# Kernel optimization log

Hardware: AMD Instinct MI355X
Metric: run time of the kernel (lower is better)

The kernel has to match this reference:

```python
"""Hybrid parallel-branch decoder trunk: DEPTH layers, each with four gated token-mixing branches and a conv-gated MLP.

Per layer (pre-norm residual):
  h = RMSNorm(x)
  one combined input projection h @ W_in, columns partitioned among:
    A  forgetting attention (FoX): softmax(q.k/sqrt(d) + F_t - F_s), F = cumsum(log sigmoid(forget logits)), QK-norm
    B  Griffin recurrent branch: causal conv(4) -> RG-LRU (associative scan) * gelu(gate branch)
    C  stick-breaking attention: A[t,s] = sigmoid(z_ts) * prod_{s<j<t} (1 - sigmoid(z_tj)), strictly causal
    M  cross-attention into 256 memory tokens (4 heads, QK-norm)
    G  four per-channel merge gates
  each branch -> its own (W_i -> D_MODEL) projection; mixed = sum_i sigmoid(G_i) * branch_i
  x += mixed @ W_out
  x += W_down( silu(causal_conv3(RMSNorm(x) @ W_gate)) * (RMSNorm(x) @ W_val) )

Inputs:  x (BATCH, SEQ, D_MODEL) float32, mem (BATCH, 256, D_MODEL) float32, per-layer parameters stacked on a leading DEPTH axis.
Output:  (BATCH, SEQ, D_MODEL).
"""
import jax, jax.numpy as jnp
from jax import lax

D_MODEL = 1024
BATCH = 2
SEQ = 8192
DEPTH = 4

N_MEM = 256
HEAD_DIM = 64
FOX_HEADS = D_MODEL // HEAD_DIM
FOX_W = FOX_HEADS * HEAD_DIM
SB_HEADS = D_MODEL // HEAD_DIM
SB_W = SB_HEADS * HEAD_DIM
LRU_W = D_MODEL
LRU_BLOCKS = D_MODEL // HEAD_DIM
LRU_BW = LRU_W // LRU_BLOCKS
LRU_CONV = 4
LRU_C = 8.0
MEM_HEADS = 4
MEM_HD = D_MODEL // MEM_HEADS
MEM_W = MEM_HEADS * MEM_HD
N_BRANCH = 4
BRANCH_W = D_MODEL
D_FF = ((8 * D_MODEL // 3 + 255) // 256) * 256
FFN_CONV = 3
Q_BLOCK = 128
EPS = 1e-6
N_IN = 3 * FOX_W + FOX_HEADS + 2 * LRU_W + 3 * SB_W + MEM_W + N_BRANCH * D_MODEL


def _column_slices():
    widths = (("fox_q", FOX_W), ("fox_k", FOX_W), ("fox_v", FOX_W), ("fox_f", FOX_HEADS),
              ("lru_x", LRU_W), ("lru_g", LRU_W),
              ("sb_q", SB_W), ("sb_k", SB_W), ("sb_v", SB_W),
              ("mem_q", MEM_W), ("gates", N_BRANCH * D_MODEL))
    out, start = {}, 0
    for name, w in widths:
        out[name] = (start, start + w)
        start += w
    return out


def _rms(x, g):
    x32 = x.astype(jnp.float32)
    y = x32 * lax.rsqrt(jnp.mean(x32 * x32, axis=-1, keepdims=True) + EPS)
    return (y * g.astype(jnp.float32)).astype(x.dtype)


def _causal_dwconv(x, w, b):
    k, s = w.shape[0], x.shape[1]
    xp = jnp.pad(x, ((0, 0), (k - 1, 0), (0, 0)))
    out = b
    for i in range(k):
        out = out + xp[:, i:i + s] * w[i]
    return out


def _heads(t, n):
    b, s, _ = t.shape
    return t.reshape(b, s, n, -1).transpose(0, 2, 1, 3)


def _merge_heads(t):
    b, h, s, d = t.shape
    return t.transpose(0, 2, 1, 3).reshape(b, s, h * d)


def _fox_attention(q, k, v, log_f):
    b, h, s, d = q.shape
    nb = s // Q_BLOCK
    scale = d ** -0.5
    cum_f = jnp.cumsum(log_f, axis=-1)
    q_blk = q.reshape(b, h, nb, Q_BLOCK, d).transpose(2, 0, 1, 3, 4)
    f_blk = cum_f.reshape(b, h, nb, Q_BLOCK).transpose(2, 0, 1, 3)
    k_pos = jnp.arange(s)

    def block(args):
        qi, fi, bi = args
        q_pos = bi * Q_BLOCK + jnp.arange(Q_BLOCK)
        logits = jnp.einsum('bhqd,bhkd->bhqk', qi, k) * scale + (fi[..., :, None] - cum_f[..., None, :])
        logits = jnp.where(k_pos[None, :] <= q_pos[:, None], logits, -jnp.inf)
        p = jax.nn.softmax(logits, axis=-1)
        return jnp.einsum('bhqk,bhkd->bhqd', p, v)

    out = lax.map(block, (q_blk, f_blk, jnp.arange(nb)))
    return out.transpose(1, 2, 0, 3, 4).reshape(b, h, s, d)


def _stick_breaking_attention(q, k, v):
    b, h, s, d = q.shape
    nb = s // Q_BLOCK
    scale = d ** -0.5
    q_blk = q.reshape(b, h, nb, Q_BLOCK, d).transpose(2, 0, 1, 3, 4)
    k_pos = jnp.arange(s)

    def block(args):
        qi, bi = args
        q_pos = bi * Q_BLOCK + jnp.arange(Q_BLOCK)
        causal = k_pos[None, :] < q_pos[:, None]
        z = jnp.einsum('bhqd,bhkd->bhqk', qi, k) * scale
        log_1m_beta = jnp.where(causal, jax.nn.log_sigmoid(-z), 0.0)
        excl = lax.cumsum(log_1m_beta, axis=3, reverse=True) - log_1m_beta
        weights = jnp.where(causal, jnp.exp(jax.nn.log_sigmoid(z) + excl), 0.0)
        return jnp.einsum('bhqk,bhkd->bhqd', weights, v)

    out = lax.map(block, (q_blk, jnp.arange(nb)))
    return out.transpose(1, 2, 0, 3, 4).reshape(b, h, s, d)


def _mem_attention(q, k, v):
    scale = q.shape[-1] ** -0.5
    p = jax.nn.softmax(jnp.einsum('bhsd,bhmd->bhsm', q, k) * scale, axis=-1)
    return jnp.einsum('bhsm,bhmd->bhsd', p, v)


def _rg_lru_branch(x, gate, conv_w, conv_b, w_a, b_a, w_x, b_x, lam):
    b, s, w = x.shape
    xc = _causal_dwconv(x, conv_w, conv_b).astype(jnp.float32)
    xg = xc.reshape(b, s, LRU_BLOCKS, LRU_BW)
    r = jax.nn.sigmoid(jnp.einsum('bsnd,nde->bsne', xg, w_a).reshape(b, s, w) + b_a)
    i = jax.nn.sigmoid(jnp.einsum('bsnd,nde->bsne', xg, w_x).reshape(b, s, w) + b_x)
    log_a = -LRU_C * r * jax.nn.softplus(-lam)
    a = jnp.exp(log_a)
    u = jnp.sqrt(-jnp.expm1(2.0 * log_a)) * (i * xc)

    def combine(c1, c2):
        a1, h1 = c1
        a2, h2 = c2
        return a1 * a2, a2 * h1 + h2

    _, hs = lax.associative_scan(combine, (a, u), axis=1)
    return hs * jax.nn.gelu(gate.astype(jnp.float32))


def setup_inputs(seed: int = 0) -> dict:
    key = jax.random.key(seed)
    ks = jax.random.split(key, 32)
    f32 = jnp.float32

    def nrm(k, shape, scale):
        return jax.random.normal(k, shape, f32) * scale

    def gain(k, shape):
        return 1.0 + 0.02 * jax.random.normal(k, shape, f32)

    res_scale = (2 * DEPTH) ** -0.5
    u = jax.random.uniform(ks[12], (DEPTH, LRU_W), f32, 0.9, 0.999)
    sig = u ** (1.0 / LRU_C)
    lru_lambda = jnp.log(sig) - jnp.log1p(-sig)
    return {
        "x": nrm(ks[0], (BATCH, SEQ, D_MODEL), 1.0),
        "mem": nrm(ks[1], (BATCH, N_MEM, D_MODEL), 1.0),
        "attn_norm_g": gain(ks[2], (DEPTH, D_MODEL)),
        "mem_norm_g": gain(ks[3], (DEPTH, D_MODEL)),
        "w_in": nrm(ks[4], (DEPTH, D_MODEL, N_IN), D_MODEL ** -0.5),
        "b_forget": jax.random.uniform(ks[5], (DEPTH, FOX_HEADS), f32, 2.0, 6.0),
        "fox_q_norm_g": gain(ks[6], (DEPTH, HEAD_DIM)),
        "fox_k_norm_g": gain(ks[7], (DEPTH, HEAD_DIM)),
        "lru_conv_w": nrm(ks[8], (DEPTH, LRU_CONV, LRU_W), LRU_CONV ** -0.5),
        "lru_conv_b": nrm(ks[9], (DEPTH, LRU_W), 0.01),
        "lru_w_a": nrm(ks[10], (DEPTH, LRU_BLOCKS, LRU_BW, LRU_BW), LRU_BW ** -0.5),
        "lru_b_a": nrm(ks[11], (DEPTH, LRU_W), 0.01),
        "lru_w_x": nrm(ks[13], (DEPTH, LRU_BLOCKS, LRU_BW, LRU_BW), LRU_BW ** -0.5),
        "lru_b_x": nrm(ks[14], (DEPTH, LRU_W), 0.01),
        "lru_lambda": lru_lambda,
        "w_mem_kv": nrm(ks[15], (DEPTH, D_MODEL, 2 * MEM_W), D_MODEL ** -0.5),
        "mem_q_norm_g": gain(ks[16], (DEPTH, MEM_HD)),
        "mem_k_norm_g": gain(ks[17], (DEPTH, MEM_HD)),
        "b_gate": nrm(ks[18], (DEPTH, N_BRANCH, D_MODEL), 0.01),
        "w_branch": nrm(ks[19], (DEPTH, N_BRANCH, BRANCH_W, D_MODEL), BRANCH_W ** -0.5),
        "w_out": nrm(ks[20], (DEPTH, D_MODEL, D_MODEL), D_MODEL ** -0.5 * res_scale),
        "ffn_norm_g": gain(ks[21], (DEPTH, D_MODEL)),
        "w_up": nrm(ks[22], (DEPTH, D_MODEL, 2 * D_FF), D_MODEL ** -0.5),
        "ffn_conv_w": nrm(ks[23], (DEPTH, FFN_CONV, D_FF), FFN_CONV ** -0.5),
        "ffn_conv_b": nrm(ks[24], (DEPTH, D_FF), 0.01),
        "w_down": nrm(ks[25], (DEPTH, D_FF, D_MODEL), D_FF ** -0.5 * res_scale),
    }


def reference(x, mem, attn_norm_g, mem_norm_g, w_in, b_forget, fox_q_norm_g, fox_k_norm_g,
              lru_conv_w, lru_conv_b, lru_w_a, lru_b_a, lru_w_x, lru_b_x, lru_lambda,
              w_mem_kv, mem_q_norm_g, mem_k_norm_g, b_gate, w_branch, w_out,
              ffn_norm_g, w_up, ffn_conv_w, ffn_conv_b, w_down):
    f32 = jnp.float32
    cols = _column_slices()
    b, s, _ = x.shape
    for l in range(DEPTH):
        h = _rms(x, attn_norm_g[l])
        w_l = w_in[l]

        def proj(name):
            lo, hi = cols[name]
            return h @ w_l[:, lo:hi]

        fq = _rms(_heads(proj("fox_q"), FOX_HEADS), fox_q_norm_g[l]).astype(f32)
        fk = _rms(_heads(proj("fox_k"), FOX_HEADS), fox_k_norm_g[l]).astype(f32)
        fv = _heads(proj("fox_v"), FOX_HEADS).astype(f32)
        log_f = jax.nn.log_sigmoid(proj("fox_f").astype(f32) + b_forget[l]).transpose(0, 2, 1)
        y_fox = _merge_heads(_fox_attention(fq, fk, fv, log_f))

        y_lru = _rg_lru_branch(proj("lru_x"), proj("lru_g"), lru_conv_w[l], lru_conv_b[l],
                               lru_w_a[l], lru_b_a[l], lru_w_x[l], lru_b_x[l], lru_lambda[l])

        sq = _heads(proj("sb_q"), SB_HEADS).astype(f32)
        sk = _heads(proj("sb_k"), SB_HEADS).astype(f32)
        sv = _heads(proj("sb_v"), SB_HEADS).astype(f32)
        y_sb = _merge_heads(_stick_breaking_attention(sq, sk, sv))

        mem_n = _rms(mem, mem_norm_g[l])
        w_kv = w_mem_kv[l]
        mk = _rms(_heads(mem_n @ w_kv[:, :MEM_W], MEM_HEADS), mem_k_norm_g[l]).astype(f32)
        mv = _heads(mem_n @ w_kv[:, MEM_W:], MEM_HEADS).astype(f32)
        mq = _rms(_heads(proj("mem_q"), MEM_HEADS), mem_q_norm_g[l]).astype(f32)
        y_mem = _merge_heads(_mem_attention(mq, mk, mv))

        branches = jnp.stack([y_fox, y_lru, y_sb, y_mem], axis=2).astype(x.dtype)
        gates = jax.nn.sigmoid(proj("gates").reshape(b, s, N_BRANCH, D_MODEL) + b_gate[l])
        projected = jnp.einsum('bsnc,ncd->bsnd', branches, w_branch[l])
        mixed = jnp.sum(gates * projected, axis=2)
        x = x + mixed @ w_out[l]

        h2 = _rms(x, ffn_norm_g[l])
        w_u = w_up[l]
        gate_pre = _causal_dwconv(h2 @ w_u[:, :D_FF], ffn_conv_w[l], ffn_conv_b[l])
        val = h2 @ w_u[:, D_FF:]
        x = x + (jax.nn.silu(gate_pre) * val) @ w_down[l]
    return x
```

## Files before the change

### kernel.hip

```cpp
#include <hip/hip_runtime.h>
#include <cstdio>
#include <cstdint>
#include <hip/hip_cooperative_groups.h>

typedef unsigned short bf16_t;
constexpr int BATCH = 2, SEQ = 8192, DM = 1024, DEPTH = 4, T = BATCH * SEQ;
constexpr int NMEM = 256, NIN = 13328, DFF = 2816;
constexpr float EPS = 1e-6f;
constexpr float LOG2E = 1.4426950408889634f;
constexpr float C2 = 0.125f * LOG2E;
constexpr float SB_THR = -104.0f;

__device__ __forceinline__ float bf2f(bf16_t b) { return __uint_as_float(((unsigned)b) << 16); }
__device__ __forceinline__ bf16_t f2bf(float f) { unsigned u = __float_as_uint(f); return (bf16_t)((u + 0x7fffu + ((u >> 16) & 1u)) >> 16); }
__device__ __forceinline__ float bfr(float f) { return bf2f(f2bf(f)); }
__device__ __forceinline__ float wave_sum(float v) {
#pragma unroll
    for (int o = 1; o < 64; o <<= 1) v += __shfl_xor(v, o);
    return v;
}
__device__ __forceinline__ float softplusf(float x) { return fmaxf(x, 0.f) + log1pf(__expf(-fabsf(x))); }
__device__ __forceinline__ float logsigmoidf(float x) { return -softplusf(-x); }
__device__ __forceinline__ float sigmoidf_(float x) { return 1.f / (1.f + __expf(-x)); }
__device__ __forceinline__ float gelu_tanh(float x) { const float u = 0.7978845608028654f * (x + 0.044715f * x * x * x); return 0.5f * x * (1.f + tanhf(u)); }
// ... 861 lines not shown
                    for (int n = 0; n < 2; ++n) *(f32x4*)(rowp + bj * 128 + n * 16) = acc[ai][bj][m][n]; }
    } };
struct EpiResid { static constexpr bool PERM = false, AFTER_DRAIN = false; const float* base; float* out;
    __device__ __forceinline__ void operator()(const AccT& acc, const pg8::Unit& u, int wr, int wc, int fr, int fq) const {
        const int row0 = u.pm * 256 + wr * 64 + fr, col0 = u.pn * 256 + wc * 32 + 4 * fq;
#pragma unroll
        for (int ai = 0; ai < 2; ++ai)
#pragma unroll
            for (int m = 0; m < 4; ++m) { const size_t off = (size_t)(row0 + ai * 128 + m * 16) * DM + col0;
#pragma unroll
                for (int bj = 0; bj < 2; ++bj)
#pragma unroll
                    for (int n = 0; n < 2; ++n) { const f32x4 b = *(const f32x4*)(base + off + bj * 128 + n * 16); *(f32x4*)(out + off + bj * 128 + n * 16) = b + acc[ai][bj][m][n]; } }
    } };
struct EpiBranch { static constexpr bool PERM = true, AFTER_DRAIN = false; const bf16_t* G; const float* bg; float* MIXF; bf16_t* MIXED;
    __device__ __forceinline__ void operator()(const AccT& acc, const pg8::Unit& u, int wr, int wc, int fr, int fq) const {
        const int i = u.pn >> 2, row0 = u.pm * 256 + wr * 64 + fr, gcol0 = u.pn * 256 + wc * 32 + 8 * fq, mcol0 = (u.pn & 3) * 256 + wc * 32 + 8 * fq;
#pragma unroll
        for (int ai = 0; ai < 2; ++ai)
#pragma unroll
            for (int m = 0; m < 4; ++m) { const int row = row0 + ai * 128 + m * 16; const bf16_t* gp = G + (size_t)row * 4096 + gcol0; const size_t mo = (size_t)row * DM + mcol0;
#pragma unroll
                for (int bj = 0; bj < 2; ++bj) { const u32x4 gw = *(const u32x4*)(gp + bj * 128); const f32x4 b0 = *(const f32x4*)(bg + gcol0 + bj * 128), b1 = *(const f32x4*)(bg + gcol0 + bj * 128 + 4);
                    f32x4 v0 = acc[ai][bj][m][0], v1 = acc[ai][bj][m][1];
                    v0[0] *= fast_sigmoid(blo(gw.x) + b0[0]); v0[1] *= fast_sigmoid(bhi(gw.x) + b0[1]); v0[2] *= fast_sigmoid(blo(gw.y) + b0[2]); v0[3] *= fast_sigmoid(bhi(gw.y) + b0[3]);
                    v1[0] *= fast_sigmoid(blo(gw.z) + b1[0]); v1[1] *= fast_sigmoid(bhi(gw.z) + b1[1]); v1[2] *= fast_sigmoid(blo(gw.w) + b1[2]); v1[3] *= fast_sigmoid(bhi(gw.w) + b1[3]);
                    if (i > 0) { v0 += *(const f32x4*)(MIXF + mo + bj * 128); v1 += *(const f32x4*)(MIXF + mo + bj * 128 + 4); }
                    if (i < 3) { *(f32x4*)(MIXF + mo + bj * 128) = v0; *(f32x4*)(MIXF + mo + bj * 128 + 4) = v1; }
                    else { u32x4 w; w.x = pk2(v0[0], v0[1]); w.y = pk2(v0[2], v0[3]); w.z = pk2(v1[0], v1[1]); w.w = pk2(v1[2], v1[3]); *(u32x4*)(MIXED + mo + bj * 128) = w; } }
                asm volatile("" ::: "memory"); }
    } };
struct EpiSexp { static constexpr bool PERM = true, AFTER_DRAIN = false; bf16_t* E; const float* mqss; float* esum; const float* cb;
    __device__ __forceinline__ void operator()(const AccT& acc, const pg8::Unit& u, int wr, int wc, int fr, int fq) const {
        const int row0 = u.pm * 256 + wr * 64 + fr, col0 = u.pn * 256 + wc * 32 + 8 * fq; const float shift = cb[0];
#pragma unroll
        for (int ai = 0; ai < 2; ++ai)
#pragma unroll
            for (int m = 0; m < 4; ++m) { const int row = row0 + ai * 128 + m * 16; const f32x4 p = *(const f32x4*)(mqss + (size_t)row * 16 + u.pn * 4);
                const float sc = rsqrtf(((p[0] + p[1]) + (p[2] + p[3])) * (1.f / 256.f) + EPS) * (1.f / 16.f); bf16_t* rowp = E + (size_t)row * DM + col0; float sum = 0.f;
#pragma unroll
                for (int bj = 0; bj < 2; ++bj) { const f32x4 v0 = acc[ai][bj][m][0], v1 = acc[ai][bj][m][1]; u32x4 w;
                    w.x = pk2(__expf(v0[0] * sc - shift), __expf(v0[1] * sc - shift)); w.y = pk2(__expf(v0[2] * sc - shift), __expf(v0[3] * sc - shift));
                    w.z = pk2(__expf(v1[0] * sc - shift), __expf(v1[1] * sc - shift)); w.w = pk2(__expf(v1[2] * sc - shift), __expf(v1[3] * sc - shift));
                    *(u32x4*)(rowp + bj * 128) = w;
                    sum += (blo(w.x) + bhi(w.x)) + (blo(w.y) + bhi(w.y)) + (blo(w.z) + bhi(w.z)) + (blo(w.w) + bhi(w.w)); }
                sum += __shfl_xor(sum, 16); sum += __shfl_xor(sum, 32); if (fq == 0) esum[(size_t)row * 16 + u.pn * 4 + wc] = sum;
                asm volatile("" ::: "memory"); }
    } };
struct EpiMemPV { static constexpr bool PERM = true, AFTER_DRAIN = false; bf16_t* Y; const float* esum;
    __device__ __forceinline__ void operator()(const AccT& acc, const pg8::Unit& u, int wr, int wc, int fr, int fq) const {
        const int row0 = u.pm * 256 + wr * 64 + fr, col0 = u.pn * 256 + wc * 32 + 8 * fq;
#pragma unroll
        for (int ai = 0; ai < 2; ++ai)
#pragma unroll
            for (int m = 0; m < 4; ++m) { const int row = row0 + ai * 128 + m * 16; const f32x4 p = *(const f32x4*)(esum + (size_t)row * 16 + u.pn * 4);
                const float il = 1.f / ((p[0] + p[1]) + (p[2] + p[3])); bf16_t* rowp = Y + (size_t)row * DM + col0;
#pragma unroll
                for (int bj = 0; bj < 2; ++bj) { const f32x4 v0 = acc[ai][bj][m][0] * il, v1 = acc[ai][bj][m][1] * il; u32x4 w; w.x = pk2(v0[0], v0[1]); w.y = pk2(v0[2], v0[3]); w.z = pk2(v1[0], v1[1]); w.w = pk2(v1[2], v1[3]);
                    *(u32x4*)(rowp + bj * 128) = w; }
                asm volatile("" ::: "memory"); }
    } };

__device__ __forceinline__ void tr_item(const float* __restrict__ W, int ldw, bf16_t* __restrict__ WT, int ldk, int nblk, LAS float* scr, int item, int lane, int ncopies, int cstride) {
    const int kb = item / nblk, nb = item % nblk, k0 = 64 * kb, n0 = 32 * nb;
#pragma unroll
    for (int i = 0; i < 32; ++i) { const int kk = 2 * i + (lane >> 5); scr[kk * 33 + (lane & 31)] = W[(size_t)(k0 + kk) * ldw + n0 + (lane & 31)]; }
    LDS_WAIT(); asm volatile("" ::: "memory");
    const int c = lane & 7;
#pragma unroll
    for (int j = 0; j < 4; ++j) { const int n = (lane >> 3) + 8 * j; const LAS float* s = scr + (8 * c) * 33 + n;
        u32x4 o; o.x = pk2(s[0 * 33], s[1 * 33]); o.y = pk2(s[2 * 33], s[3 * 33]); o.z = pk2(s[4 * 33], s[5 * 33]); o.w = pk2(s[6 * 33], s[7 * 33]);
        for (int cp = 0; cp < ncopies; ++cp) *(u32x4*)(WT + (size_t)(n0 + n) * ldk + k0 + 8 * c + cp * cstride) = o; }
    LDS_WAIT(); asm volatile("" ::: "memory");
}
__device__ __forceinline__ void norm_row(f32x4 (&v)[4], const float* __restrict__ g, bf16_t* __restrict__ hrow, const LAS float* WfT, bool do_logf, const float* __restrict__ bfg, float* __restrict__ LOGF, int row, int lane) {
    const f32x4* gr = (const f32x4*)g; float ss = 0.f;
#pragma unroll
    for (int j = 0; j < 4; ++j) ss += (v[j][0] * v[j][0] + v[j][1] * v[j][1]) + (v[j][2] * v[j][2] + v[j][3] * v[j][3]);
    ss = wave_sum(ss);
    const float rstd = rsqrtf(ss * (1.f / DM) + EPS);
#pragma unroll
    for (int j = 0; j < 4; ++j) { v[j] = v[j] * rstd * gr[lane + 64 * j];
        uint2 o; o.x = pk2(v[j][0], v[j][1]); o.y = pk2(v[j][2], v[j][3]); ((uint2*)hrow)[lane + 64 * j] = o; }
    if (do_logf) {
        float p[16];
#pragma unroll
        for (int h = 0; h < 16; ++h) { float a = 0.f;
#pragma unroll
            for (int j = 0; j < 4; ++j) { const f32x4 w = *(const LAS f32x4*)(WfT + h * 1024 + (lane + 64 * j) * 4); a += (v[j][0] * w[0] + v[j][1] * w[1]) + (v[j][2] * w[2] + v[j][3] * w[3]); }
            p[h] = a; if ((h & 3) == 3) __builtin_amdgcn_sched_barrier(0); }
        const bool b5 = lane & 32, b4 = lane & 16, b3 = lane & 8, b2 = lane & 4;
        float q8[8], q4[4], q2[2];
#pragma unroll
        for (int i = 0; i < 8; ++i) { const float send = b5 ? p[i] : p[i + 8], keep = b5 ? p[i + 8] : p[i]; q8[i] = keep + __shfl_xor(send, 32); }
#pragma unroll
        for (int i = 0; i < 4; ++i) { const float send = b4 ? q8[i] : q8[i + 4], keep = b4 ? q8[i + 4] : q8[i]; q4[i] = keep + __shfl_xor(send, 16); }
#pragma unroll
        for (int i = 0; i < 2; ++i) { const float send = b3 ? q4[i] : q4[i + 2], keep = b3 ? q4[i + 2] : q4[i]; q2[i] = keep + __shfl_xor(send, 8); }
        float q1 = (b2 ? q2[1] : q2[0]) + __shfl_xor(b2 ? q2[0] : q2[1], 4);
        q1 += __shfl_xor(q1, 2); q1 += __shfl_xor(q1, 1);
        const int h = (b5 ? 8 : 0) + (b4 ? 4 : 0) + (b3 ? 2 : 0) + (b2 ? 1 : 0);
        if ((lane & 3) == 0) { const int b = row / SEQ, t = row % SEQ; LOGF[((size_t)b * 16 + h) * SEQ + t] = logsigmoidf(q1 + bfg[h]); }
    }
}
__device__ __forceinline__ void norm_rows(const float* __restrict__ x, int nrows, int gw, int NGW, const float* __restrict__ g, bf16_t* __restrict__ H, const LAS float* WfT, bool do_logf, const float* __restrict__ bfg, float* __restrict__ LOGF, int lane) {
    f32x4 nx[4];
    if (gw < nrows) {
#pragma unroll
        for (int j = 0; j < 4; ++j) nx[j] = ((const f32x4*)(x + (size_t)gw * DM))[lane + 64 * j]; }
    for (int m = gw; m < nrows; m += NGW) {
        f32x4 v[4];
#pragma unroll
        for (int j = 0; j < 4; ++j) v[j] = nx[j];
        if (m + NGW < nrows) {
#pragma unroll
            for (int j = 0; j < 4; ++j) nx[j] = ((const f32x4*)(x + (size_t)(m + NGW) * DM))[lane + 64 * j]; }
        norm_row(v, g, H + (size_t)m * DM, WfT, do_logf, bfg, LOGF, m, lane);
    }
}
__device__ __forceinline__ void headnorm64_row(bf16_t* row, const float* __restrict__ g, float scale, int lane) {
    u32x4* p = (u32x4*)row + lane * 2; u32x4 a = p[0], b = p[1];
    float v[16] = {blo(a.x), bhi(a.x), blo(a.y), bhi(a.y), blo(a.z), bhi(a.z), blo(a.w), bhi(a.w), blo(b.x), bhi(b.x), blo(b.y), bhi(b.y), blo(b.z), bhi(b.z), blo(b.w), bhi(b.w)};
    float ss = 0.f;
#pragma unroll
    for (int i = 0; i < 16; ++i) ss += v[i] * v[i];
    ss += __shfl_xor(ss, 1); ss += __shfl_xor(ss, 2);
    const float rstd = rsqrtf(ss * (1.f / 64.f) + EPS) * scale; const f32x4* gp = (const f32x4*)(g + (lane & 3) * 16);
#pragma unroll
    for (int i = 0; i < 4; ++i) { const f32x4 gg = gp[i]; v[4 * i] *= rstd * gg[0]; v[4 * i + 1] *= rstd * gg[1]; v[4 * i + 2] *= rstd * gg[2]; v[4 * i + 3] *= rstd * gg[3]; }
    a.x = pk2(v[0], v[1]); a.y = pk2(v[2], v[3]); a.z = pk2(v[4], v[5]); a.w = pk2(v[6], v[7]); b.x = pk2(v[8], v[9]); b.y = pk2(v[10], v[11]); b.z = pk2(v[12], v[13]); b.w = pk2(v[14], v[15]);
    p[0] = a; p[1] = b;
}
__device__ __forceinline__ void cumsum_block(const float* __restrict__ src, float* __restrict__ dst, LAS float* part, int tid) {
    const int lane = tid & 63, wave = tid >> 6; const f32x4* s4 = (const f32x4*)(src + tid * 16); float v[16]; float s = 0.f;
#pragma unroll
    for (int i = 0; i < 4; ++i) { const f32x4 x = s4[i]; s += x[0]; v[4 * i] = s; s += x[1]; v[4 * i + 1] = s; s += x[2]; v[4 * i + 2] = s; s += x[3]; v[4 * i + 3] = s; }
    float incl = s;
#pragma unroll
    for (int o = 1; o < 64; o <<= 1) { const float t_ = __shfl_up(incl, o); if (lane >= o) incl += t_; }
    __syncthreads();
    if (lane == 63) part[wave] = incl;
    __syncthreads();
    float off = incl - s;
    for (int w = 0; w < wave; ++w) off += part[w];
    f32x4* d4 = (f32x4*)(dst + tid * 16);
#pragma unroll
    for (int i = 0; i < 4; ++i) d4[i] = (f32x4){off + v[4 * i], off + v[4 * i + 1], off + v[4 * i + 2], off + v[4 * i + 3]};
}

__device__ __forceinline__ float neg_expm1_small(float x) {
    const float p = -x * (1.f + x * (0.5f + x * (0.16666667f + x * (0.041666668f + x * (0.0083333338f + x * 0.0013888889f)))));
    return x > -0.25f ? p : 1.f - __expf(x);
}
constexpr int LRU_XCB = 0, LRU_WT = 9216, LRU_R = LRU_WT + 18432, LRU_SEG = LRU_R + 33792;
template <bool FINAL> __device__ __forceinline__ void lru_load(int it, int n, const bf16_t* __restrict__ LX, const bf16_t* __restrict__ LG, float (&xw)[11], float (&gl)[8], int tid) {
    const int b = it >> 11, c = (it >> 4) & 127, e = tid & 63, tg = tid >> 6, ch = n * 64 + e, t0 = c * 64 + tg * 8;
#pragma unroll
    for (int j = 0; j < 11; ++j) { const int t = t0 + j - 3; xw[j] = t >= 0 ? bf2f(LX[((size_t)b * SEQ + t) * DM + ch]) : 0.f; }
    if (FINAL) {
#pragma unroll
        for (int j = 0; j < 8; ++j) gl[j] = bf2f(LG[((size_t)b * SEQ + t0 + j) * DM + ch]); }
}
template <bool FINAL> __device__ __forceinline__ void lru_item(int b, int c, int n, const float (&xw)[11], const float (&gl)[8], bf16_t* __restrict__ YL,
        const float w0, const float w1, const float w2, const float w3, const float bc, const float bA, const float bX,
        const float spl, float* APROD, float* HEND, LAS unsigned char* lds, int tid, int kseg) {
    const int e = tid & 63, tg = tid >> 6, ch = n * 64 + e, lane = e, wv = tg;
    LAS float* R = (LAS float*)(lds + LRU_R);
    LAS float* segP = (LAS float*)(lds + LRU_SEG);
    LAS float* segH = segP + 512, *carP = segH + 512 + (b * 8) * 64, *carH = carP + 1024;
    const int t0 = c * 64 + tg * 8; const size_t row0 = (size_t)b * SEQ + t0;
    float xc[8];
#pragma unroll
    for (int j = 0; j < 8; ++j) { xc[j] = bc + w3 * xw[j + 3] + w2 * xw[j + 2] + w1 * xw[j + 1] + w0 * xw[j]; *(LAS bf16_t*)(lds + LRU_XCB + (tg * 8 + j) * 144 + e * 2) = f2bf(xc[j]); }
    LDS_BAR();
    { const int th = wv & 1, cb = wv >> 1, r32 = lane & 31, hi = lane >> 5; f32x16_t acc = {};
#pragma unroll
        for (int ks = 0; ks < 4; ++ks) { const bf16x8_t af = *(const LAS bf16x8_t*)(lds + LRU_XCB + (32 * th + r32) * 144 + (16 * ks + 8 * hi) * 2), bfr = *(const LAS bf16x8_t*)(lds + LRU_WT + (32 * cb + r32) * 144 + (16 * ks + 8 * hi) * 2);
            acc = __builtin_amdgcn_mfma_f32_32x32x16_bf16(af, bfr, acc, 0, 0, 0); }
#pragma unroll
        for (int r = 0; r < 16; ++r) R[(32 * th + (r & 3) + 8 * (r >> 2) + 4 * hi) * 132 + 32 * cb + r32] = acc[r]; }
    LDS_BAR();
    float av[8], uv[8]; float P = 1.f, Hh = 0.f;
#pragma unroll
    for (int j = 0; j < 8; ++j) { const float ra = bA + R[(tg * 8 + j) * 132 + e], ri = bX + R[(tg * 8 + j) * 132 + 64 + e];
        const float rr = fast_sigmoid(ra), ii = fast_sigmoid(ri); const float la = -8.f * rr * spl; av[j] = __expf(la); uv[j] = __builtin_amdgcn_sqrtf(neg_expm1_small(2.f * la)) * (ii * xc[j]);
        Hh = av[j] * Hh + uv[j]; P *= av[j]; }
    segP[tg * 64 + e] = P; segH[tg * 64 + e] = Hh;
    LDS_BAR();
    if (FINAL) {
        float h = 0.f;
        for (int s = 0; s <= kseg; ++s) h = carP[s * 64 + e] * h + carH[s * 64 + e];
        for (int t2 = 0; t2 < tg; ++t2) h = segP[t2 * 64 + e] * h + segH[t2 * 64 + e];
#pragma unroll
        for (int j = 0; j < 8; ++j) { h = av[j] * h + uv[j]; YL[(row0 + j) * DM + ch] = f2bf(h * fast_gelu(gl[j])); }
    } else if (tg == 7) {
        float h = 0.f, p = 1.f;
#pragma unroll
        for (int s = 0; s < 8; ++s) { h = segP[s * 64 + e] * h + segH[s * 64 + e]; p *= segP[s * 64 + e]; }
        const size_t si = ((size_t)b * 128 + c) * DM + ch; APROD[si] = p; HEND[si] = h;
    }
}
template <bool FINAL> __device__ __forceinline__ void lru_pass(int l, int bx, int G, const float* const* in, const bf16_t* LX, const bf16_t* LG, bf16_t* YL, float* APROD, float* HEND, LAS unsigned char* lds, int tid) {
    const int n = bx & 15, e = tid & 63, ch = n * 64 + e;
    { const float* wa = in[10] + (size_t)l * 65536 + (size_t)n * 4096; const float* wx = in[12] + (size_t)l * 65536 + (size_t)n * 4096;
        for (int i = tid; i < 8192; i += MEGA_THREADS) { const int mat = i >> 12, d = (i >> 6) & 63, ee = i & 63; *(LAS bf16_t*)(lds + LRU_WT + (mat * 64 + ee) * 144 + d * 2) = f2bf(mat ? wx[i & 4095] : wa[i & 4095]); } }
    const float* cw = in[8] + (size_t)l * 4 * DM; const float w0 = cw[ch], w1 = cw[DM + ch], w2 = cw[2 * DM + ch], w3 = cw[3 * DM + ch], bc = in[9][l * DM + ch];
    const float bA = in[11][l * DM + ch], bX = in[13][l * DM + ch], spl = softplusf(-in[14][l * DM + ch]);
    if (FINAL) {
        const int c0 = bx >> 4, tg = tid >> 6; LAS float* carP = (LAS float*)(lds + LRU_SEG) + 1024, *carH = carP + 1024;
#pragma unroll
        for (int b = 0; b < 2; ++b) { const int lo = tg == 0 ? 0 : c0 + 16 * (tg - 1), hi = c0 + 16 * tg; float A[16], Hc[16];
#pragma unroll
            for (int i = 0; i < 16; ++i) { const int cc = lo + i; const bool ok = cc < hi; const size_t si = ((size_t)b * 128 + (ok ? cc : 0)) * DM + ch; A[i] = ok ? APROD[si] : 1.f; Hc[i] = ok ? HEND[si] : 0.f; }
            float cp = 1.f, chh = 0.f;
#pragma unroll
            for (int i = 0; i < 16; ++i) { chh = A[i] * chh + Hc[i]; cp *= A[i]; }
            carP[(b * 8 + tg) * 64 + e] = cp; carH[(b * 8 + tg) * 64 + e] = chh; }
    }
    float xwn[11], gln[8];
#pragma unroll
    for (int j = 0; j < 8; ++j) gln[j] = 0.f;
    lru_load<FINAL>(bx, n, LX, LG, xwn, gln, tid);
    __syncthreads();
    for (int it = bx; it < 4096; it += G) {
        float xw[11], gl[8];
#pragma unroll
        for (int j = 0; j < 11; ++j) xw[j] = xwn[j];
#pragma unroll
        for (int j = 0; j < 8; ++j) gl[j] = gln[j];
        if (it + G < 4096) lru_load<FINAL>(it + G, n, LX, LG, xwn, gln, tid);
        lru_item<FINAL>(it >> 11, (it >> 4) & 127, n, xw, gl, YL, w0, w1, w2, w3, bc, bA, bX, spl, APROD, HEND, lds, tid, ((it >> 4) & 127) >> 4);
    }
    __syncthreads();
}

constexpr int SB_WIN = 13, SB_KOFF = 0, SB_VOFF = SB_WIN * 32 * 144, SB_SCR = SB_VOFF + SB_WIN * 4096;
static_assert(SB_SCR + 8 * 4096 <= MEGA_LDS - 64, "stick-breaking LDS map");
__device__ __forceinline__ void sb_wave(int b, int h, int qw0, int kt_lo, const bf16_t* Q, const bf16_t* __restrict__ K, const bf16_t* __restrict__ V, bf16_t* O, LAS unsigned char* lds, int wave, int lane) {
    const int r32 = lane & 31, hi = lane >> 5; const size_t rowbase = (size_t)b * SEQ;
    const bf16_t* Qw = Q + (rowbase + qw0) * DM + h * 64;
    bf16x8_t qr[4];
#pragma unroll
    for (int d0 = 0; d0 < 4; ++d0) qr[d0] = *(const bf16x8_t*)(Qw + (size_t)r32 * DM + d0 * 16 + hi * 8);
    const bf16_t* Kh = K + rowbase * DM + h * 64; const bf16_t* Vh = V + rowbase * DM + h * 64;
    f32x16_t o0 = {}, o1 = {}; float R = 0.f; const int qabs = qw0 + r32;
    LAS unsigned char* scr = lds + SB_SCR + wave * 4096;
    for (int kt = qw0 >> 5; kt >= 0; --kt) {
        bf16x8_t kf[4]; const LAS unsigned char* vl;
        if (kt >= kt_lo) {
#pragma unroll
            for (int d0 = 0; d0 < 4; ++d0) kf[d0] = *(const LAS bf16x8_t*)(lds + SB_KOFF + ((kt - kt_lo) * 32 + r32) * 144 + d0 * 32 + hi * 16);
            vl = lds + SB_VOFF + (kt - kt_lo) * 4096;
        } else {
#pragma unroll
            for (int d0 = 0; d0 < 4; ++d0) kf[d0] = *(const bf16x8_t*)(Kh + (size_t)(kt * 32 + r32) * DM + d0 * 16 + hi * 8);
#pragma unroll
            for (int it = 0; it < 4; ++it) { const int chunk = lane + 64 * it, row = chunk >> 3, c16 = chunk & 7; const u32x4 vq = *(const u32x4*)(Vh + (size_t)(kt * 32 + row) * DM + c16 * 8);
                *(LAS u32x4*)(scr + (c16 >> 2) * 2048 + row * 64 + (c16 & 3) * 16) = vq; }
            vl = scr;
        }
        f32x16_t st = {};
#pragma unroll
        for (int d0 = 0; d0 < 4; ++d0) st = __builtin_amdgcn_mfma_f32_32x32x16_bf16(kf[d0], qr[d0], st, 0, 0, 0);
        float l1[16], lb[16]; bool val[16];
#pragma unroll
        for (int r = 0; r < 16; ++r) { const int kv = kt * 32 + (r & 3) + 8 * (r >> 2) + 4 * hi; val[r] = kv < qabs; const float z = st[r] * 0.125f; const float sp = fast_softplus(z); l1[r] = val[r] ? -sp : 0.f; lb[r] = z - sp; }
        float w[16]; float tail = 0.f;
#pragma unroll
        for (int g = 3; g >= 0; --g) { const float qs = (l1[4 * g] + l1[4 * g + 1]) + (l1[4 * g + 2] + l1[4 * g + 3]); const float pq = __shfl_xor(qs, 32);
            const float after = tail + (hi == 0 ? pq : 0.f) + R; tail += qs + pq;
            const float e2 = l1[4 * g + 3], e1 = e2 + l1[4 * g + 2], e0 = e1 + l1[4 * g + 1];
            w[4 * g + 3] = val[4 * g + 3] ? __expf(lb[4 * g + 3] + after) : 0.f; w[4 * g + 2] = val[4 * g + 2] ? __expf(lb[4 * g + 2] + after + e2) : 0.f;
            w[4 * g + 1] = val[4 * g + 1] ? __expf(lb[4 * g + 1] + after + e1) : 0.f; w[4 * g] = val[4 * g] ? __expf(lb[4 * g] + after + e0) : 0.f; }
        R += tail;
        u32x4 p0, p1; p0.x = attn_body::cvtpk_s(w[0], w[1]); p0.y = attn_body::cvtpk_s(w[2], w[3]); p0.z = attn_body::cvtpk_s(w[4], w[5]); p0.w = attn_body::cvtpk_s(w[6], w[7]);
        p1.x = attn_body::cvtpk_s(w[8], w[9]); p1.y = attn_body::cvtpk_s(w[10], w[11]); p1.z = attn_body::cvtpk_s(w[12], w[13]); p1.w = attn_body::cvtpk_s(w[14], w[15]);
        const bf16x8_t pa0 = __builtin_bit_cast(bf16x8_t, p0), pa1 = __builtin_bit_cast(bf16x8_t, p1);
        const attn_body::lds_cptr vp = (attn_body::lds_cptr)vl + (4 * hi + ((lane & 15) >> 2)) * 64 + ((lane >> 4) & 1) * 32 + (lane & 3) * 8;
#define SB_VF(d0, s) ({ const attn_body::s16x4 lo_ = attn_body::vtr(vp + (d0) * 2048 + (s) * 1024), hi_ = attn_body::vtr(vp + (d0) * 2048 + (s) * 1024 + 512); \
            (bf16x8_t){lo_[0], lo_[1], lo_[2], lo_[3], hi_[0], hi_[1], hi_[2], hi_[3]}; })
        o0 = __builtin_amdgcn_mfma_f32_32x32x16_bf16(pa0, SB_VF(0, 0), o0, 0, 0, 0);
        o1 = __builtin_amdgcn_mfma_f32_32x32x16_bf16(pa0, SB_VF(1, 0), o1, 0, 0, 0);
        o0 = __builtin_amdgcn_mfma_f32_32x32x16_bf16(pa1, SB_VF(0, 1), o0, 0, 0, 0);
        o1 = __builtin_amdgcn_mfma_f32_32x32x16_bf16(pa1, SB_VF(1, 1), o1, 0, 0, 0);
#undef SB_VF
        if (__all(R < SB_THR)) break;
    }
    bf16_t* Ow = O + (rowbase + qw0) * DM + h * 64;
#pragma unroll
    for (int r = 0; r < 16; ++r) { const int q = (r & 3) + 8 * (r >> 2) + 4 * hi; Ow[(size_t)q * DM + r32] = f2bf(o0[r]); Ow[(size_t)q * DM + 32 + r32] = f2bf(o1[r]); }
}
__device__ __forceinline__ void sb_unit(int b, int h, int q0, const bf16_t* Q, const bf16_t* __restrict__ K, const bf16_t* __restrict__ V, bf16_t* O, LAS unsigned char* lds, int tid) {
    const int lane = tid & 63, wave = __builtin_amdgcn_readfirstlane(tid >> 6);
    const int kt_hi = (q0 >> 5) + 8, kt_lo = kt_hi - SB_WIN > 0 ? kt_hi - SB_WIN : 0, nch = (kt_hi - kt_lo) * 256;
    const bf16_t* Kh = K + ((size_t)b * SEQ + kt_lo * 32) * DM + h * 64; const bf16_t* Vh = V + ((size_t)b * SEQ + kt_lo * 32) * DM + h * 64;
#pragma unroll
    for (int hb = 0; hb < 2; ++hb) {
        u32x4 kq[4], vq[4];
#pragma unroll
        for (int i = 0; i < 4; ++i) { const int idx = tid + MEGA_THREADS * (4 * hb + i), row = idx >> 3, c16 = idx & 7;
            if (idx < nch) { kq[i] = *(const u32x4*)(Kh + (size_t)row * DM + c16 * 8); vq[i] = *(const u32x4*)(Vh + (size_t)row * DM + c16 * 8); } }
#pragma unroll
        for (int i = 0; i < 4; ++i) { const int idx = tid + MEGA_THREADS * (4 * hb + i), row = idx >> 3, c16 = idx & 7;
            if (idx < nch) { *(LAS u32x4*)(lds + SB_KOFF + row * 144 + c16 * 16) = kq[i];
                *(LAS u32x4*)(lds + SB_VOFF + (row >> 5) * 4096 + (c16 >> 2) * 2048 + (row & 31) * 64 + (c16 & 3) * 16) = vq[i]; } }
    }
    __syncthreads();
    sb_wave(b, h, q0 + wave * 32, kt_lo, Q, K, V, O, lds, wave, lane);
    __syncthreads();
}

#ifndef DBG_NOLOGF
#define DBG_NOLOGF 0
#endif
#ifndef EN_FOX
#define EN_FOX 1
#endif
#ifndef EN_SB
#define EN_SB 1
#endif
#ifndef EN_LRU
#define EN_LRU 1
#endif
#ifndef EN_GEMM
#define EN_GEMM 1
#endif
#ifndef EN_THIN
#define EN_THIN 1
#endif
enum { SUB_CONV = 1, SUB_NORM = 2, SUB_HEADNORM = 4, SUB_CUMSUM = 8, SUB_LRU = 16, SUB_SB = 32, SUB_MEM = 64, SUB_FOX = 128, SUB_ALL = 255 };
constexpr int N_PRO = 3, N_PER_LAYER = 10, N_PHASES = N_PRO + DEPTH * N_PER_LAYER;
struct MArgs { Ptrs P; int ph_lo, ph_hi, sub, pad; };

__global__ void __launch_bounds__(MEGA_THREADS, 2) mega(MArgs a) {
    extern __shared__ __attribute__((aligned(16))) unsigned char lds_raw[];
    LAS unsigned char* lds = (LAS unsigned char*)lds_raw;
    cg::grid_group grid = cg::this_grid();
    { volatile LAS unsigned* st0 = (volatile LAS unsigned*)(lds + XB_LDS_OFF); if (threadIdx.x == 0) { st0[0] = 0u; st0[1] = 0u; } __syncthreads();
      if (a.ph_hi - a.ph_lo > 2) (void)xcd_barrier_post((unsigned*)(a.P.ws + WS_BAR), st0); }
    for (int ph = a.ph_lo; ph < a.ph_hi; ++ph) {
    int tid = threadIdx.x; asm volatile("" : "+v"(tid));
    const int lane = tid & 63, wave = __builtin_amdgcn_readfirstlane(tid >> 6);
    int zs = 0; asm volatile("" : "+s"(zs));
    const int G = gridDim.x + zs, bx = blockIdx.x + zs, sub = a.sub + zs, vcu = (G % 8 == 0) ? (bx % 8) * (G / 8) + bx / 8 : bx;
    const int gw = vcu * NWV + wave, NGW = G * NWV;
    unsigned char* ws = a.P.ws + zs; const float* const* in = a.P.in + zs; float* out = a.P.out + zs;
    bf16_t* H = (bf16_t*)(ws + WS_H); bf16_t* PROJ = (bf16_t*)(ws + WS_PROJ); bf16_t* GATES = (bf16_t*)(ws + WS_GATES); bf16_t* Eb = (bf16_t*)(ws + WS_E);
    bf16_t *FQ = PROJ, *FK = PROJ + (size_t)T * DM, *FV = PROJ + 2 * (size_t)T * DM, *LX = PROJ + 3 * (size_t)T * DM, *LG = PROJ + 4 * (size_t)T * DM, *SQ = PROJ + 5 * (size_t)T * DM,
           *SK = PROJ + 6 * (size_t)T * DM, *SV = PROJ + 7 * (size_t)T * DM, *MQ = PROJ + 8 * (size_t)T * DM;
    bf16_t* YL = (bf16_t*)(ws + WS_YL);
    float *LOGF = (float*)(ws + WS_LOGF), *FB = (float*)(ws + WS_FB), *MQSS = (float*)(ws + WS_MQSS), *ESUM = (float*)(ws + WS_ESUM), *CB = (float*)(ws + WS_CB);
    bf16_t* MEMN = (bf16_t*)(ws + WS_MEMN); float* MEMRAW = (float*)(ws + WS_MEMRAW); bf16_t *MK = (bf16_t*)(ws + WS_MK), *MVT = (bf16_t*)(ws + WS_MVT);
    float *APROD = (float*)(ws + WS_LRU), *HEND = APROD + (size_t)BATCH * 128 * DM;
    bf16_t* WKVT = (bf16_t*)(ws + WS_WKVT);
    bf16_t *WIN_T = (bf16_t*)(ws + WS_WT + WT_IN), *WBR_T = (bf16_t*)(ws + WS_WT + WT_BR), *WOUT_T = (bf16_t*)(ws + WS_WT + WT_OUT), *WUP_T = (bf16_t*)(ws + WS_WT + WT_UP), *WDN_T = (bf16_t*)(ws + WS_WT + WT_DN);
    bf16_t *GV = (bf16_t*)(ws + WS_GV), *ACT = (bf16_t*)(ws + WS_ACT);

        if (ph < N_PRO) {
            if (ph == 0) {
                LAS float* scr = (LAS float*)(lds + wave * 8448);
                for (int it = gw; it < 4 * 1024; it += NGW) { const int l = it >> 10; tr_item(in[15] + (size_t)l * DM * 2048, 2048, WKVT + (size_t)l * 2048 * DM, DM, 64, scr, it & 1023, lane, 1, 0); }
                for (int l = 0; l < 4; ++l) norm_rows(in[1], 512, gw, NGW, in[3] + l * DM, MEMN + (size_t)l * 512 * DM, (const LAS float*)lds, false, nullptr, nullptr, lane);
            } else if (ph == 1) {
                LocOrder<LocMemKV> S; S.so.init(4 * 512, 2048, G, bx); S.loc = LocMemKV{(const char*)MEMN, (const char*)WKVT};
                if (EN_GEMM) pg8::gemm_phase<EpiF32, LocOrder<LocMemKV>, true, true>(lds, pg8::Gemm{DM, DM, DM}, S, EpiF32{MEMRAW, 2048, 0});
            } else {
                for (int m = gw; m < 4 * 512; m += NGW) { const int l = m >> 9, r = m & 511, b = r >> 8, mi = r & 255; const float* raw = MEMRAW + (size_t)m * 2048;
                    const f32x4 gk = *(const f32x4*)(in[17] + l * 256 + lane * 4), gq = *(const f32x4*)(in[16] + l * 256 + lane * 4); const f32x4 gg = gk * gq;
#pragma unroll
                    for (int h = 0; h < 4; ++h) { const f32x4 k = *(const f32x4*)(raw + h * 256 + lane * 4); const float ss = wave_sum((k[0] * k[0] + k[1] * k[1]) + (k[2] * k[2] + k[3] * k[3]));
                        const float rstd = rsqrtf(ss * (1.f / 256.f) + EPS); uint2 o; o.x = pk2(k[0] * rstd * gg[0], k[1] * rstd * gg[1]); o.y = pk2(k[2] * rstd * gg[2], k[3] * rstd * gg[3]);
                        *(uint2*)(MK + ((size_t)l * 512 + (size_t)b * 256 + mi) * DM + h * 256 + lane * 4) = o;
                        const f32x4 v = *(const f32x4*)(raw + 1024 + h * 256 + lane * 4); bf16_t* vt = MVT + (size_t)l * 512 * DM + (((size_t)b * 4 + h) * 256 + lane * 4) * 256 + mi;
                        vt[0] = f2bf(v[0]); vt[256] = f2bf(v[1]); vt[512] = f2bf(v[2]); vt[768] = f2bf(v[3]); }
                    if (r == 0) { float mx = fmaxf(fmaxf(fabsf(gg[0]), fabsf(gg[1])), fmaxf(fabsf(gg[2]), fabsf(gg[3])));
#pragma unroll
                        for (int o = 1; o < 64; o <<= 1) mx = fmaxf(mx, __shfl_xor(mx, o));
                        if (lane == 0) CB[l] = 16.f * mx; } }
            }
        } else {
            const int l = (ph - N_PRO) / N_PER_LAYER, sp = (ph - N_PRO) % N_PER_LAYER;
            const float* xcur = l == 0 ? in[0] : out;
            if (sp == 0) {
                if (sub & SUB_NORM) { LAS float* WfT = (LAS float*)lds; const float* wf = in[4] + (size_t)l * DM * NIN + 3072;
// ... 173 lines not shown
```

Measured before the change: 7.474 ms.

## Double LRU chunk length to 128 tokens and batch weight staging loads

The RG-LRU pass now processes 128-token chunks instead of 64, giving 16 timesteps per thread and two MFMA accumulators per wave. This halves the number of work items, per-item barriers and carry records, and shortens the carry scan. Weight staging into LDS now issues all global loads before converting and storing, to overlap load latency. The cost is higher register pressure (19+16 floats per prefetch buffer), a longer serial recurrence per thread, and fewer items to spread across blocks, which may hurt load balance.

```diff
diff --git a/kernel.hip b/kernel.hip
--- a/kernel.hip
+++ b/kernel.hip
@@ -1037,37 +1037,40 @@
     const float p = -x * (1.f + x * (0.5f + x * (0.16666667f + x * (0.041666668f + x * (0.0083333338f + x * 0.0013888889f)))));
     return x > -0.25f ? p : 1.f - __expf(x);
 }
-constexpr int LRU_XCB = 0, LRU_WT = 9216, LRU_R = LRU_WT + 18432, LRU_SEG = LRU_R + 33792;
-template <bool FINAL> __device__ __forceinline__ void lru_load(int it, int n, const bf16_t* __restrict__ LX, const bf16_t* __restrict__ LG, float (&xw)[11], float (&gl)[8], int tid) {
-    const int b = it >> 11, c = (it >> 4) & 127, e = tid & 63, tg = tid >> 6, ch = n * 64 + e, t0 = c * 64 + tg * 8;
-#pragma unroll
-    for (int j = 0; j < 11; ++j) { const int t = t0 + j - 3; xw[j] = t >= 0 ? bf2f(LX[((size_t)b * SEQ + t) * DM + ch]) : 0.f; }
+constexpr int LRU_TK = 128, LRU_NCH = SEQ / LRU_TK;
+constexpr int LRU_XCB = 0, LRU_WT = LRU_TK * 144, LRU_R = LRU_WT + 18432, LRU_SEG = LRU_R + LRU_TK * 528;
+static_assert(LRU_SEG + 4096 + 4096 <= MEGA_LDS - 64, "lru LDS map");
+template <bool FINAL> __device__ __forceinline__ void lru_load(int it, int n, const bf16_t* __restrict__ LX, const bf16_t* __restrict__ LG, float (&xw)[19], float (&gl)[16], int tid) {
+    const int b = it >> 10, c = (it >> 4) & 63, e = tid & 63, tg = tid >> 6, ch = n * 64 + e, t0 = c * LRU_TK + tg * 16;
+#pragma unroll
+    for (int j = 0; j < 19; ++j) { const int t = t0 + j - 3; xw[j] = t >= 0 ? bf2f(LX[((size_t)b * SEQ + t) * DM + ch]) : 0.f; }
     if (FINAL) {
 #pragma unroll
-        for (int j = 0; j < 8; ++j) gl[j] = bf2f(LG[((size_t)b * SEQ + t0 + j) * DM + ch]); }
-}
-template <bool FINAL> __device__ __forceinline__ void lru_item(int b, int c, int n, const float (&xw)[11], const float (&gl)[8], bf16_t* __restrict__ YL,
+        for (int j = 0; j < 16; ++j) gl[j] = bf2f(LG[((size_t)b * SEQ + t0 + j) * DM + ch]); }
+}
+template <bool FINAL> __device__ __forceinline__ void lru_item(int b, int c, int n, const float (&xw)[19], const float (&gl)[16], bf16_t* __restrict__ YL,
         const float w0, const float w1, const float w2, const float w3, const float bc, const float bA, const float bX,
         const float spl, float* APROD, float* HEND, LAS unsigned char* lds, int tid, int kseg) {
     const int e = tid & 63, tg = tid >> 6, ch = n * 64 + e, lane = e, wv = tg;
     LAS float* R = (LAS float*)(lds + LRU_R);
     LAS float* segP = (LAS float*)(lds + LRU_SEG);
-    LAS float* segH = segP + 512, *carP = segH + 512 + (b * 8) * 64, *carH = carP + 1024;
-    const int t0 = c * 64 + tg * 8; const size_t row0 = (size_t)b * SEQ + t0;
-    float xc[8];
-#pragma unroll
-    for (int j = 0; j < 8; ++j) { xc[j] = bc + w3 * xw[j + 3] + w2 * xw[j + 2] + w1 * xw[j + 1] + w0 * xw[j]; *(LAS bf16_t*)(lds + LRU_XCB + (tg * 8 + j) * 144 + e * 2) = f2bf(xc[j]); }
+    LAS float* segH = segP + 512, *carP = segH + 512 + (b * 4) * 64, *carH = carP + 512;
+    const int t0 = c * LRU_TK + tg * 16; const size_t row0 = (size_t)b * SEQ + t0;
+    float xc[16];
+#pragma unroll
+    for (int j = 0; j < 16; ++j) { xc[j] = bc + w3 * xw[j + 3] + w2 * xw[j + 2] + w1 * xw[j + 1] + w0 * xw[j]; *(LAS bf16_t*)(lds + LRU_XCB + (tg * 16 + j) * 144 + e * 2) = f2bf(xc[j]); }
     LDS_BAR();
-    { const int th = wv & 1, cb = wv >> 1, r32 = lane & 31, hi = lane >> 5; f32x16_t acc = {};
-#pragma unroll
-        for (int ks = 0; ks < 4; ++ks) { const bf16x8_t af = *(const LAS bf16x8_t*)(lds + LRU_XCB + (32 * th + r32) * 144 + (16 * ks + 8 * hi) * 2), bfr = *(const LAS bf16x8_t*)(lds + LRU_WT + (32 * cb + r32) * 144 + (16 * ks + 8 * hi) * 2);
-            acc = __builtin_amdgcn_mfma_f32_32x32x16_bf16(af, bfr, acc, 0, 0, 0); }
-#pragma unroll
-        for (int r = 0; r < 16; ++r) R[(32 * th + (r & 3) + 8 * (r >> 2) + 4 * hi) * 132 + 32 * cb + r32] = acc[r]; }
+    { const int tq = wv & 3, cbh = wv >> 2, r32 = lane & 31, hi = lane >> 5; f32x16_t acc0 = {}, acc1 = {};
+#pragma unroll
+        for (int ks = 0; ks < 4; ++ks) { const bf16x8_t af = *(const LAS bf16x8_t*)(lds + LRU_XCB + (32 * tq + r32) * 144 + (16 * ks + 8 * hi) * 2);
+            const bf16x8_t b0 = *(const LAS bf16x8_t*)(lds + LRU_WT + (64 * cbh + r32) * 144 + (16 * ks + 8 * hi) * 2), b1 = *(const LAS bf16x8_t*)(lds + LRU_WT + (64 * cbh + 32 + r32) * 144 + (16 * ks + 8 * hi) * 2);
+            acc0 = __builtin_amdgcn_mfma_f32_32x32x16_bf16(af, b0, acc0, 0, 0, 0); acc1 = __builtin_amdgcn_mfma_f32_32x32x16_bf16(af, b1, acc1, 0, 0, 0); }
+#pragma unroll
+        for (int r = 0; r < 16; ++r) { const int ro = (32 * tq + (r & 3) + 8 * (r >> 2) + 4 * hi) * 132 + 64 * cbh + r32; R[ro] = acc0[r]; R[ro + 32] = acc1[r]; } }
     LDS_BAR();
-    float av[8], uv[8]; float P = 1.f, Hh = 0.f;
-#pragma unroll
-    for (int j = 0; j < 8; ++j) { const float ra = bA + R[(tg * 8 + j) * 132 + e], ri = bX + R[(tg * 8 + j) * 132 + 64 + e];
+    float av[16], uv[16]; float P = 1.f, Hh = 0.f;
+#pragma unroll
+    for (int j = 0; j < 16; ++j) { const float ra = bA + R[(tg * 16 + j) * 132 + e], ri = bX + R[(tg * 16 + j) * 132 + 64 + e];
         const float rr = fast_sigmoid(ra), ii = fast_sigmoid(ri); const float la = -8.f * rr * spl; av[j] = __expf(la); uv[j] = __builtin_amdgcn_sqrtf(neg_expm1_small(2.f * la)) * (ii * xc[j]);
         Hh = av[j] * Hh + uv[j]; P *= av[j]; }
     segP[tg * 64 + e] = P; segH[tg * 64 + e] = Hh;
@@ -1077,44 +1080,47 @@
         for (int s = 0; s <= kseg; ++s) h = carP[s * 64 + e] * h + carH[s * 64 + e];
         for (int t2 = 0; t2 < tg; ++t2) h = segP[t2 * 64 + e] * h + segH[t2 * 64 + e];
 #pragma unroll
-        for (int j = 0; j < 8; ++j) { h = av[j] * h + uv[j]; YL[(row0 + j) * DM + ch] = f2bf(h * fast_gelu(gl[j])); }
+        for (int j = 0; j < 16; ++j) { h = av[j] * h + uv[j]; YL[(row0 + j) * DM + ch] = f2bf(h * fast_gelu(gl[j])); }
     } else if (tg == 7) {
         float h = 0.f, p = 1.f;
 #pragma unroll
         for (int s = 0; s < 8; ++s) { h = segP[s * 64 + e] * h + segH[s * 64 + e]; p *= segP[s * 64 + e]; }
-        const size_t si = ((size_t)b * 128 + c) * DM + ch; APROD[si] = p; HEND[si] = h;
+        const size_t si = ((size_t)b * LRU_NCH + c) * DM + ch; APROD[si] = p; HEND[si] = h;
     }
 }
 template <bool FINAL> __device__ __forceinline__ void lru_pass(int l, int bx, int G, const float* const* in, const bf16_t* LX, const bf16_t* LG, bf16_t* YL, float* APROD, float* HEND, LAS unsigned char* lds, int tid) {
     const int n = bx & 15, e = tid & 63, ch = n * 64 + e;
     { const float* wa = in[10] + (size_t)l * 65536 + (size_t)n * 4096; const float* wx = in[12] + (size_t)l * 65536 + (size_t)n * 4096;
-        for (int i = tid; i < 8192; i += MEGA_THREADS) { const int mat = i >> 12, d = (i >> 6) & 63, ee = i & 63; *(LAS bf16_t*)(lds + LRU_WT + (mat * 64 + ee) * 144 + d * 2) = f2bf(mat ? wx[i & 4095] : wa[i & 4095]); } }
+        float wv_[16];
+#pragma unroll
+        for (int k = 0; k < 16; ++k) { const int i = tid + MEGA_THREADS * k; wv_[k] = (i >> 12) ? wx[i & 4095] : wa[i & 4095]; }
+#pragma unroll
+        for (int k = 0; k < 16; ++k) { const int i = tid + MEGA_THREADS * k, mat = i >> 12, d = (i >> 6) & 63, ee = i & 63; *(LAS bf16_t*)(lds + LRU_WT + (mat * 64 + ee) * 144 + d * 2) = f2bf(wv_[k]); } }
     const float* cw = in[8] + (size_t)l * 4 * DM; const float w0 = cw[ch], w1 = cw[DM + ch], w2 = cw[2 * DM + ch], w3 = cw[3 * DM + ch], bc = in[9][l * DM + ch];
     const float bA = in[11][l * DM + ch], bX = in[13][l * DM + ch], spl = softplusf(-in[14][l * DM + ch]);
     if (FINAL) {
-        const int c0 = bx >> 4, tg = tid >> 6; LAS float* carP = (LAS float*)(lds + LRU_SEG) + 1024, *carH = carP + 1024;
-#pragma unroll
-        for (int b = 0; b < 2; ++b) { const int lo = tg == 0 ? 0 : c0 + 16 * (tg - 1), hi = c0 + 16 * tg; float A[16], Hc[16];
-#pragma unroll
-            for (int i = 0; i < 16; ++i) { const int cc = lo + i; const bool ok = cc < hi; const size_t si = ((size_t)b * 128 + (ok ? cc : 0)) * DM + ch; A[i] = ok ? APROD[si] : 1.f; Hc[i] = ok ? HEND[si] : 0.f; }
-            float cp = 1.f, chh = 0.f;
-#pragma unroll
-            for (int i = 0; i < 16; ++i) { chh = A[i] * chh + Hc[i]; cp *= A[i]; }
-            carP[(b * 8 + tg) * 64 + e] = cp; carH[(b * 8 + tg) * 64 + e] = chh; }
-    }
-    float xwn[11], gln[8];
-#pragma unroll
-    for (int j = 0; j < 8; ++j) gln[j] = 0.f;
+        const int c0 = bx >> 4, tg = tid >> 6, b = tg >> 2, sg = tg & 3; LAS float* carP = (LAS float*)(lds + LRU_SEG) + 1024, *carH = carP + 512;
+        const int lo = sg == 0 ? 0 : c0 + 16 * (sg - 1), hi = c0 + 16 * sg; float A[16], Hc[16];
+#pragma unroll
+        for (int i = 0; i < 16; ++i) { const int cc = lo + i; const bool ok = cc < hi; const size_t si = ((size_t)b * LRU_NCH + (ok ? cc : 0)) * DM + ch; A[i] = ok ? APROD[si] : 1.f; Hc[i] = ok ? HEND[si] : 0.f; }
+        float cp = 1.f, chh = 0.f;
+#pragma unroll
+        for (int i = 0; i < 16; ++i) { chh = A[i] * chh + Hc[i]; cp *= A[i]; }
+        carP[(b * 4 + sg) * 64 + e] = cp; carH[(b * 4 + sg) * 64 + e] = chh;
+    }
+    float xwn[19], gln[16];
+#pragma unroll
+    for (int j = 0; j < 16; ++j) gln[j] = 0.f;
     lru_load<FINAL>(bx, n, LX, LG, xwn, gln, tid);
     __syncthreads();
-    for (int it = bx; it < 4096; it += G) {
-        float xw[11], gl[8];
-#pragma unroll
-        for (int j = 0; j < 11; ++j) xw[j] = xwn[j];
-#pragma unroll
-        for (int j = 0; j < 8; ++j) gl[j] = gln[j];
-        if (it + G < 4096) lru_load<FINAL>(it + G, n, LX, LG, xwn, gln, tid);
-        lru_item<FINAL>(it >> 11, (it >> 4) & 127, n, xw, gl, YL, w0, w1, w2, w3, bc, bA, bX, spl, APROD, HEND, lds, tid, ((it >> 4) & 127) >> 4);
+    for (int it = bx; it < 2048; it += G) {
+        float xw[19], gl[16];
+#pragma unroll
+        for (int j = 0; j < 19; ++j) xw[j] = xwn[j];
+#pragma unroll
+        for (int j = 0; j < 16; ++j) gl[j] = gln[j];
+        if (it + G < 2048) lru_load<FINAL>(it + G, n, LX, LG, xwn, gln, tid);
+        lru_item<FINAL>(it >> 10, (it >> 4) & 63, n, xw, gl, YL, w0, w1, w2, w3, bc, bA, bX, spl, APROD, HEND, lds, tid, ((it >> 4) & 63) >> 4);
     }
     __syncthreads();
 }
```

After: 7.438 ms. Within noise of the previous version (-0.5%).
